# Kernel tuning notes

Measured on AMD Instinct MI355X. Metric: run time of the kernel, lower is better.

The kernel has to match this reference:

```python
"""Hybrid YOCO-style decoder trunk: differential-attention layers, then forgetting-attention layers sharing one K/V.

Inputs:
  x         (BATCH, SEQ, D_MODEL) float32   residual-stream input
  p         (DEPTH, BATCH, SEQ, 256) float32 per-layer input embeddings
  positions (BATCH, SEQ) int32              token positions (rotary)
  plus all learned parameters (see setup_inputs).
Output:
  (BATCH, SEQ, D_MODEL) final-RMSNorm'd residual stream.
"""
import math
import jax, jax.numpy as jnp
from jax import lax

D_MODEL = 1024
BATCH = 4
SEQ = 8192
DEPTH = 4

PLE_DIM = 256
N_A_LAYERS = DEPTH // 2
N_B_LAYERS = DEPTH - N_A_LAYERS
DIFF_HEAD_DIM = 64
DIFF_HEADS = D_MODEL // (2 * DIFF_HEAD_DIM)
FOX_HEAD_DIM = 64
FOX_HEADS = D_MODEL // FOX_HEAD_DIM
D_FF = 4 * D_MODEL
ROT_DIM = DIFF_HEAD_DIM // 4
ROPE_THETA = 500000.0
BLOCK_Q = 128
RMS_EPS = 1e-6


def _rms_norm(x, gain):
    xf = x.astype(jnp.float32)
    y = xf * lax.rsqrt(jnp.mean(xf * xf, axis=-1, keepdims=True) + RMS_EPS)
    return (y * gain.astype(jnp.float32)).astype(x.dtype)


def _rope_tables(positions, dtype):
    inv_freq = 1.0 / (ROPE_THETA ** (jnp.arange(0, ROT_DIM, 2, dtype=jnp.float32) / ROT_DIM))
    ang = positions.astype(jnp.float32)[..., None] * inv_freq
    return jnp.cos(ang).astype(dtype), jnp.sin(ang).astype(dtype)


def _partial_rope(x, cos, sin):
    cos = cos[:, :, None, None, :]
    sin = sin[:, :, None, None, :]
    half = ROT_DIM // 2
    x1 = x[..., :half]
    x2 = x[..., half:ROT_DIM]
    return jnp.concatenate([x1 * cos - x2 * sin, x2 * cos + x1 * sin, x[..., ROT_DIM:]], axis=-1)


def _to_blocks(t):
    b, s = t.shape[:2]
    t = t.reshape((b, s // BLOCK_Q, BLOCK_Q) + t.shape[2:])
    return jnp.moveaxis(t, 1, 0)


def _from_blocks(t):
    t = jnp.moveaxis(t, 0, 1)
    return t.reshape((t.shape[0], t.shape[1] * t.shape[2]) + t.shape[3:])


def _causal_mask(blk, s):
    q_idx = blk * BLOCK_Q + jnp.arange(BLOCK_Q)
    return jnp.arange(s)[None, :] <= q_idx[:, None]


def _diff_attention(hn, w_qkv, lam_params, subln_gain, w_o, cos, sin, layer_idx):
    """Differential attention: (softmax(Q1K1^T) - lambda softmax(Q2K2^T)) V, per-head RMSNorm."""
    b, s, _ = hn.shape
    q, k, v = jnp.split(hn @ w_qkv, 3, axis=-1)
    q = _partial_rope(q.reshape(b, s, DIFF_HEADS, 2, DIFF_HEAD_DIM), cos, sin)
    k = _partial_rope(k.reshape(b, s, DIFF_HEADS, 2, DIFF_HEAD_DIM), cos, sin)
    v = v.reshape(b, s, DIFF_HEADS, 2 * DIFF_HEAD_DIM)
    lam_init = 0.8 - 0.6 * math.exp(-0.3 * layer_idx)
    lp = lam_params.astype(jnp.float32)
    lam = jnp.exp(jnp.sum(lp[0] * lp[1])) - jnp.exp(jnp.sum(lp[2] * lp[3])) + lam_init
    scale = DIFF_HEAD_DIM ** -0.5

    def block(args):
        qb, blk = args
        sc = jnp.einsum('bqhcd,bkhcd->bhcqk', qb, k).astype(jnp.float32) * scale
        sc = jnp.where(_causal_mask(blk, s), sc, -jnp.inf)
        pr = jax.nn.softmax(sc, axis=-1)
        a = pr[:, :, 0] - lam * pr[:, :, 1]
        return jnp.einsum('bhqk,bkhe->bqhe', a.astype(v.dtype), v)

    o = _from_blocks(lax.map(block, (_to_blocks(q), jnp.arange(s // BLOCK_Q))))
    o = _rms_norm(o, subln_gain) * (1.0 - lam_init)
    return o.reshape(b, s, -1) @ w_o


def _fox_shared_kv(h, kv_norm, kv_w, kv_b_f):
    """Shared K, V and cumulative log forget gates, computed once from the stream after the last A layer."""
    b, s, _ = h.shape
    proj = _rms_norm(h, kv_norm) @ kv_w
    k = proj[..., :D_MODEL].reshape(b, s, FOX_HEADS, FOX_HEAD_DIM)
    v = proj[..., D_MODEL:2 * D_MODEL].reshape(b, s, FOX_HEADS, FOX_HEAD_DIM)
    f_logit = (proj[..., 2 * D_MODEL:] + kv_b_f).astype(jnp.float32)
    c = jnp.cumsum(jax.nn.log_sigmoid(f_logit), axis=1)
    return k, v, c


def _fox_attention(hn, w_q, w_o, k, v, c):
    """Forgetting attention: softmax(q k^T / sqrt(d) + c[t] - c[s]) v, causal, no rotary."""
    b, s, _ = hn.shape
    q = (hn @ w_q).reshape(b, s, FOX_HEADS, FOX_HEAD_DIM)
    scale = FOX_HEAD_DIM ** -0.5
    c_k = jnp.moveaxis(c, 1, 2)

    def block(args):
        qb, cq, blk = args
        sc = jnp.einsum('bqhd,bkhd->bhqk', qb, k).astype(jnp.float32) * scale
        sc = sc + jnp.moveaxis(cq, 1, 2)[..., :, None] - c_k[:, :, None, :]
        sc = jnp.where(_causal_mask(blk, s), sc, -jnp.inf)
        pr = jax.nn.softmax(sc, axis=-1)
        return jnp.einsum('bhqk,bkhd->bqhd', pr.astype(v.dtype), v)

    o = _from_blocks(lax.map(block, (_to_blocks(q), _to_blocks(c), jnp.arange(s // BLOCK_Q))))
    return o.reshape(b, s, -1) @ w_o


def setup_inputs(seed: int = 0) -> dict:
    key = jax.random.key(seed)
    ks = jax.random.split(key, 24)

    def nrm(k, shape, scale):
        return jax.random.normal(k, shape, jnp.float32) * scale

    def gain(k, shape):
        return 1.0 + 0.01 * jax.random.normal(k, shape, jnp.float32)

    offsets = jax.random.randint(ks[2], (BATCH, 1), 0, 4096, dtype=jnp.int32)
    positions = (offsets + jnp.arange(SEQ, dtype=jnp.int32)[None, :]).astype(jnp.int32)
    return {
        "x": nrm(ks[0], (BATCH, SEQ, D_MODEL), 1.0),
        "p": nrm(ks[1], (DEPTH, BATCH, SEQ, PLE_DIM), 1.0),
        "positions": positions,
        "a_attn_norm": gain(ks[3], (N_A_LAYERS, D_MODEL)),
        "a_w_qkv": nrm(ks[4], (N_A_LAYERS, D_MODEL, 3 * D_MODEL), D_MODEL ** -0.5),
        "a_lambda": nrm(ks[5], (N_A_LAYERS, 4, DIFF_HEAD_DIM), 0.1),
        "a_subln": gain(ks[6], (N_A_LAYERS, 2 * DIFF_HEAD_DIM)),
        "a_w_o": nrm(ks[7], (N_A_LAYERS, D_MODEL, D_MODEL), D_MODEL ** -0.5),
        "kv_norm": gain(ks[8], (D_MODEL,)),
        "kv_w": nrm(ks[9], (D_MODEL, 2 * D_MODEL + FOX_HEADS), D_MODEL ** -0.5),
        "kv_b_f": jax.random.uniform(ks[10], (FOX_HEADS,), jnp.float32, 1.0, 5.0),
        "b_attn_norm": gain(ks[11], (N_B_LAYERS, D_MODEL)),
        "b_w_q": nrm(ks[12], (N_B_LAYERS, D_MODEL, D_MODEL), D_MODEL ** -0.5),
        "b_w_o": nrm(ks[13], (N_B_LAYERS, D_MODEL, D_MODEL), D_MODEL ** -0.5),
        "mlp_norm": gain(ks[14], (DEPTH, D_MODEL)),
        "mlp_w1": nrm(ks[15], (DEPTH, D_MODEL, D_FF), D_MODEL ** -0.5),
        "mlp_w2": nrm(ks[16], (DEPTH, D_FF, D_MODEL), D_FF ** -0.5),
        "ple_gate_norm": gain(ks[17], (DEPTH, D_MODEL)),
        "ple_gate_w": nrm(ks[18], (DEPTH, D_MODEL, D_MODEL), D_MODEL ** -0.5),
        "ple_w": nrm(ks[19], (DEPTH, PLE_DIM, D_MODEL), PLE_DIM ** -0.5),
        "final_norm": gain(ks[20], (D_MODEL,)),
    }


def reference(x, p, positions, a_attn_norm, a_w_qkv, a_lambda, a_subln, a_w_o, kv_norm, kv_w, kv_b_f,
              b_attn_norm, b_w_q, b_w_o, mlp_norm, mlp_w1, mlp_w2, ple_gate_norm, ple_gate_w, ple_w,
              final_norm):
    cos, sin = _rope_tables(positions, x.dtype)
    h = x
    for i in range(DEPTH):
        if i < N_A_LAYERS:
            h = h + _diff_attention(_rms_norm(h, a_attn_norm[i]), a_w_qkv[i], a_lambda[i], a_subln[i],
                                    a_w_o[i], cos, sin, i)
        else:
            j = i - N_A_LAYERS
            if j == 0:
                k_sh, v_sh, c_sh = _fox_shared_kv(h, kv_norm, kv_w, kv_b_f)
            h = h + _fox_attention(_rms_norm(h, b_attn_norm[j]), b_w_q[j], b_w_o[j], k_sh, v_sh, c_sh)
        hn = _rms_norm(h, mlp_norm[i])
        h = h + jnp.square(jax.nn.relu(hn @ mlp_w1[i])) @ mlp_w2[i]
        gate = jax.nn.sigmoid(_rms_norm(h, ple_gate_norm[i]) @ ple_gate_w[i])
        h = h + (p[i] @ ple_w[i]) * gate
    return _rms_norm(h, final_norm)
```

## Files before the change

### kernel.hip

```cpp
#include <hip/hip_runtime.h>
#include <cstdio>
#include <cstdint>
namespace pg8 {
#define PG8_LAS __attribute__((address_space(3)))
typedef unsigned short bf16_t;
typedef short bf16x8 __attribute__((ext_vector_type(8)));
typedef float f32x4 __attribute__((ext_vector_type(4)));
typedef unsigned u32x4 __attribute__((ext_vector_type(4)));
constexpr int BM = 256, BK = 64, HALF = 128, HTB = HALF * BK * 2  , STAGE_BYTES = 8 * HTB, NXCD = 8, WGM = 8;

__host__ __device__ __forceinline__ int lds_byte(int r, int c) { const int st = (r >> 4) * 2 + (c >> 5), rr = r & 15, cc = c & 31, ob = rr * 64 + cc * 2; return st * 1024 + (ob ^ (((ob >> 9) & 1) << 5)); }
__host__ __device__ __forceinline__ void stage_rc(int b, int& R, int& C) { const int st = b / 1024, sb = b % 1024, swz = sb ^ (((sb >> 9) & 1) << 5); R = (st >> 1) * 16 + swz / 64; C = (st & 1) * 32 + (swz % 64) / 2; }
__host__ __device__ __forceinline__ int perm32(int rho) { const int n = rho >> 4, i = rho & 15; return 8 * (i >> 2) + 4 * n + (i & 3); }

struct Unit { int pm, pn; };
struct Gemm { const bf16_t* A; const bf16_t* Bt; int M, N, K; };

struct StaticOrder {
    int nM, nN, nwg, G, c;
    __host__ __device__ void init(int M, int N, int G_, int c_) { nM = M / BM; nN = N / BM; nwg = nM * nN; G = G_; c = c_; }
    __host__ __device__ bool next(int i, Unit& u) const {
        const long L = (long)i * G + c; if (L >= nwg) return false;
        int wgid = (int)L; { const int q = nwg / NXCD, r = nwg % NXCD, xcd = wgid % NXCD, off = wgid / NXCD; wgid = (xcd < r ? xcd * (q + 1) : r * (q + 1) + (xcd - r) * q) + off; }
        const int nig = WGM * nN, gid = wgid / nig, fm = gid * WGM, gsz = (nM - fm) < WGM ? (nM - fm) : WGM;
// ... 380 lines not shown
    if constexpr(BIAS){ binit(C0,C1,bp0+(t)*256,nm); SBAR(); } \
    VRD(0); SBAR(); float sacc=(P0[0]+P0[1]); \
    GAPA(C0=__builtin_amdgcn_mfma_f32_32x32x16_bf16(kf[0],qr[0],BIAS?C0:negm,0,0,0), P0[2],P0[3],P0[4],P0[5],     pw0[0]=PKW(P0,0), pw0[1]=PKW(P0,2), pw0); \
    VRD(4); SBAR(); GAPA(C1=__builtin_amdgcn_mfma_f32_32x32x16_bf16(kf[1],qr[0],BIAS?C1:negm,0,0,0), P0[6],P0[7],P0[8],P0[9],     pw0[2]=PKW(P0,4), pw0[3]=PKW(P0,6), pw0); \
    VRD(1); SBAR(); GAPA(C0=__builtin_amdgcn_mfma_f32_32x32x16_bf16(kf[2],qr[1],C0,0,0,0),   P0[10],P0[11],P0[12],P0[13], pw1[0]=PKW(P0,8), pw1[1]=PKW(P0,10), pw1); \
    VRD(5); SBAR(); GAPA(C1=__builtin_amdgcn_mfma_f32_32x32x16_bf16(kf[3],qr[1],C1,0,0,0),   P0[14],P0[15],P1[0],P1[1],   pw1[2]=PKW(P0,12),pw1[3]=PKW(P0,14), pw1); \
    VRD(2); SBAR(); GAPA(C0=__builtin_amdgcn_mfma_f32_32x32x16_bf16(kf[4],qr[2],C0,0,0,0),   P1[2],P1[3],P1[4],P1[5],     pw2[0]=PKW(P1,0), pw2[1]=PKW(P1,2), pw2); \
    VRD(6); SBAR(); GAPA(C1=__builtin_amdgcn_mfma_f32_32x32x16_bf16(kf[5],qr[2],C1,0,0,0),   P1[6],P1[7],P1[8],P1[9],     pw2[2]=PKW(P1,4), pw2[3]=PKW(P1,6), pw2); \
    VRD(3); SBAR(); GAPA(C0=__builtin_amdgcn_mfma_f32_32x32x16_bf16(kf[6],qr[3],C0,0,0,0),   P1[10],P1[11],P1[12],P1[13], pw3[0]=PKW(P1,8), pw3[1]=PKW(P1,10), pw3); \
    VRD(7); SBAR(); GAPA(C1=__builtin_amdgcn_mfma_f32_32x32x16_bf16(kf[7],qr[3],C1,0,0,0),   P1[14],P1[15],0.f,0.f,       pw3[2]=PKW(P1,12),pw3[3]=PKW(P1,14), pw3); \
    l_reg+=sacc; \
    if(GK){DMA_K((t)+3,sl_cur);} if(GV){DMA_V((t)+1,sl_next);} \
    CMASK(C0,C1,t); \
    { float a=MX3(C0[0],C0[1],C1[0]),b=MX3(C0[2],C0[3],C1[1]); a=MX3(a,C1[2],C1[3]); \
      _Pragma("unroll") for(int r=4;r<16;r+=4){a=MX3(a,C0[r],C0[r+1]);b=MX3(b,C0[r+2],C0[r+3]);a=MX3(a,C1[r],C1[r+1]);b=MX3(b,C1[r+2],C1[r+3]);} \
      float rm=__builtin_fmaxf(a,b); { auto rr=__builtin_amdgcn_permlane32_swap(__float_as_uint(rm),__float_as_uint(rm),false,false); rm=__builtin_fmaxf(__uint_as_float(rr[0]),__uint_as_float(rr[1])); } \
      resc=false; \
      if(__builtin_expect(__any(rm>(float)THRL),0)){ const float dl=__builtin_fmaxf(rm,0.f); mhat+=dl; \
        _Pragma("unroll") for(int r=0;r<16;++r){C0[r]-=dl;C1[r]-=dl;} \
        if constexpr(BIAS){ nm=cqv-mhat; } else { _Pragma("unroll") for(int r=0;r<16;++r)negm[r]=-mhat; asm volatile("":"+v"(negm)); } \
        const float f=__builtin_amdgcn_exp2f(-dl); l_reg*=f; if(hi==0)wsf[r32]=f; resc=true; } } \
    SBAR(); \
    GAPB(o[0]=__builtin_amdgcn_mfma_f32_32x32x16_bf16(PAF(0),VFR(0),o[0],0,0,0), C0,0); \
    GAPB(o[1]=__builtin_amdgcn_mfma_f32_32x32x16_bf16(PAF(0),VFR(4),o[1],0,0,0), C0,4); \
    KRD(GL,0); GAPB(o[0]=__builtin_amdgcn_mfma_f32_32x32x16_bf16(PAF(1),VFR(1),o[0],0,0,0), C0,8); \
    KRD(GL,1); GAPB(o[1]=__builtin_amdgcn_mfma_f32_32x32x16_bf16(PAF(1),VFR(5),o[1],0,0,0), C0,12); \
    KRD(GL,2); GAPB(o[0]=__builtin_amdgcn_mfma_f32_32x32x16_bf16(PAF(2),VFR(2),o[0],0,0,0), C1,0); \
    KRD(GL,3); GAPB(o[1]=__builtin_amdgcn_mfma_f32_32x32x16_bf16(PAF(2),VFR(6),o[1],0,0,0), C1,4); \
    GAPB(o[0]=__builtin_amdgcn_mfma_f32_32x32x16_bf16(PAF(3),VFR(3),o[0],0,0,0), C1,8); \
    GAPB(o[1]=__builtin_amdgcn_mfma_f32_32x32x16_bf16(PAF(3),VFR(7),o[1],0,0,0), C1,12); \
    }while(0)
  int t=1;
  #undef CMASK
  #define CMASK(P0,P1,t) do{}while(0)
  for(;t+5<NT;t+=2){
    STEP(pB0,pB1,pA0,pA1,t,true,true,true);     WAIT_BAR(2); RESC(); ROT();
    STEP(pA0,pA1,pB0,pB1,t+1,true,true,true);   WAIT_BAR(2); RESC(); ROT();
  }
  #undef CMASK
  #define CMASK(P0,P1,t) do{int jb_=(t)-(NT-4); if(jb_>=0)cmask(P0,P1,jb_,qrel,hi);}while(0)
  #define ENDW(tt) do{ if((tt)+3<NT){WAIT_BAR(2);} else if((tt)+2<NT){WAIT_BAR(1);} else {WAIT_BAR(0);} }while(0)
  for(;t+1<NT;t+=2){
    STEP(pB0,pB1,pA0,pA1,t,(t+3<NT),(t+1<NT),(t+1<NT));       ENDW(t);   RESC(); ROT();
    STEP(pA0,pA1,pB0,pB1,t+1,(t+4<NT),(t+2<NT),(t+2<NT));     ENDW(t+1); RESC(); ROT();
  }
  STEP(pB0,pB1,pA0,pA1,NT-1,false,false,false); RESC();
  { float sacc=pB0[0]+pB0[1]; _Pragma("unroll") for(int r=2;r<16;++r)sacc+=pB0[r]; _Pragma("unroll") for(int r=0;r<16;++r)sacc+=pB1[r]; l_reg+=sacc;
    pw0=(u32x4){PKW(pB0,0),PKW(pB0,2),PKW(pB0,4),PKW(pB0,6)};pw1=(u32x4){PKW(pB0,8),PKW(pB0,10),PKW(pB0,12),PKW(pB0,14)};pw2=(u32x4){PKW(pB1,0),PKW(pB1,2),PKW(pB1,4),PKW(pB1,6)};pw3=(u32x4){PKW(pB1,8),PKW(pB1,10),PKW(pB1,12),PKW(pB1,14)};
    SBAR(); pv(o,vb0+sl_cur,PAF(0),PAF(1),PAF(2),PAF(3)); }
  #undef PKW
  #undef PAF
  #undef VFR
  #undef PIN
  #undef MX3
  #undef GAPA
  #undef GAPB
  #undef EX
  #undef VRD
  #undef KRD
  #undef STEP
  #undef ENDW
  {auto rr=__builtin_amdgcn_permlane32_swap(__float_as_uint(l_reg),__float_as_uint(l_reg),false,false);l_reg=__uint_as_float(rr[0])+__uint_as_float(rr[1]);}
  if(hi==0)wsf[32+r32]=l_reg;asm volatile("s_waitcnt lgkmcnt(0)":::"memory");
  float rli[16];
  #pragma unroll
  for(int r=0;r<16;++r)rli[r]=__builtin_amdgcn_rcpf(wsf[32+crow(r,hi)]);
  bf16*Ow=O+(rowbase+q0+wid*QBLK)*DM+co;
  { bf16*stg=(bf16*)(shm+LDS_OST)+wid*2048;
    #pragma unroll
    for(int r=0;r<16;++r){const int orow=crow(r,hi);
      #pragma unroll
      for(int d0=0;d0<2;++d0)stg[orow*64+d0*32+r32]=__float2bfloat16(o[d0][r]*rli[r]);}
    asm volatile("s_waitcnt lgkmcnt(0)":::"memory");
    #pragma unroll
    for(int i=0;i<4;++i){const int row=i*8+(lane>>3),ch=lane&7; const u32x4 v=*(const u32x4*)(stg+row*64+ch*8); ATTN_STORE16(Ow+(long)row*DM+ch*8,v);} }
  asm volatile("s_waitcnt lgkmcnt(0)\n\ts_barrier":::"memory");
  #undef DMA_K
  #undef DMA_V
  #undef CMASK
  #undef START
  #undef RESC
  #undef ROT
}
constexpr int ATTN_LDS_BYTES=LDS_BYTES;
#undef SBAR
#undef WAIT_BAR
}
#include <hip/hip_cooperative_groups.h>
namespace cg = cooperative_groups;
#ifndef MK_SPLIT
#define MK_SPLIT 0
#endif
constexpr int NWAVES = 8;
constexpr int BATCH = 4, SEQ = 8192, T = BATCH * SEQ, D = 1024, FF = 4096, PLE = 256, DEPTH = 4, NFH = 16;
constexpr int TH = T / 2;
constexpr size_t MiB = 1u << 20;
constexpr size_t WS_ROWSS = 8 * MiB;
constexpr size_t WS_CS = 2 * MiB;
constexpr size_t WS_FLOG = 4 * MiB;
constexpr size_t WS_CK = 6 * MiB;
constexpr size_t W_QKV = 16 * MiB;
constexpr size_t W_O = 23 * MiB;
constexpr size_t W_1 = 25 * MiB;
constexpr size_t W_2 = 33 * MiB;
constexpr size_t W_PLE = 41 * MiB;
constexpr size_t W_G = 42 * MiB;
constexpr size_t WS_HBX = 48 * MiB, WS_HBY = 112 * MiB, WS_R1 = 176 * MiB, WS_PL = 432 * MiB, WS_END = 496 * MiB;
constexpr int RING_BYTES = 131072, LDS_BYTES = 147456;
static_assert(attn_body::ATTN_LDS_BYTES <= RING_BYTES, "attention LDS");

#define GAS __attribute__((address_space(1)))
#define LAS __attribute__((address_space(3)))
typedef unsigned short bf16;
typedef unsigned v4u __attribute__((ext_vector_type(4)));
typedef float f32x4 __attribute__((ext_vector_type(4)));
#define LDS_WAIT() asm volatile("s_waitcnt lgkmcnt(0)" ::: "memory")
__device__ __forceinline__ unsigned f2bf(float f) { unsigned u = __builtin_bit_cast(unsigned, f); return (u + 0x7fffu + ((u >> 16) & 1u)) >> 16; }
__device__ __forceinline__ unsigned pk2(float lo, float hi) { return f2bf(lo) | (f2bf(hi) << 16); }
__device__ __forceinline__ float wave_sum(float v) {
    v += pg8::lane_xor<1>(v); v += pg8::lane_xor<2>(v); v += pg8::lane_xor<4>(v); v += pg8::lane_xor<8>(v); v += pg8::lane_xor<16>(v);
    return pg8::half_sum(v);
}

constexpr int N_PHASES = 1 + 9 + 9 + 9 + 8 + 1;
enum { K_PRO = 0, K_QKVA, K_ATTA, K_COMB, K_QKVB, K_SCAN, K_ATTB, K_RES, K_W1, K_GATE, K_FIN };
struct Args { const float* in[21]; float* out; unsigned char* ws; float inv_freq[8]; int ph_lo, ph_hi; int prog[N_PHASES + 1]; };

#define CAS __attribute__((address_space(4)))
struct Frame { LAS unsigned char* lds; int tid, lane, wave, vcu, G; const CAS Args* a; };

__device__ __forceinline__ void transpose_item(const float* W, int ldw, int coff, int ncols, int K, const float* gain, bf16* WT, int row_off, LAS float* scr, int item, int nblk, int lane) {
    const int kb = item / nblk, nb = item % nblk, k0 = 64 * kb, n0 = 32 * nb;
#pragma unroll 8
    for (int i = 0; i < 32; ++i) { const int kk = 2 * i + (lane >> 5), n = n0 + (lane & 31);
        float v = (n < ncols) ? W[(size_t)(k0 + kk) * ldw + coff + n] : 0.f; if (gain) v *= gain[k0 + kk]; scr[kk * 33 + (lane & 31)] = v; }
    LDS_WAIT(); asm volatile("" ::: "memory");
    const int c = lane & 7;
#pragma unroll
    for (int j = 0; j < 4; ++j) { const int n = (lane >> 3) + 8 * j; const LAS float* s = scr + (8 * c) * 33 + n;
        v4u o; o.x = pk2(s[0 * 33], s[1 * 33]); o.y = pk2(s[2 * 33], s[3 * 33]); o.z = pk2(s[4 * 33], s[5 * 33]); o.w = pk2(s[6 * 33], s[7 * 33]);
        *(GAS v4u*)(WT + (size_t)(row_off + n0 + n) * K + k0 + 8 * c) = o; }
    LDS_WAIT(); asm volatile("" ::: "memory");
}

__device__ __forceinline__ void convert_layer(Frame& F, int L) {
    const CAS Args& A = *F.a; unsigned char* ws = A.ws;
    LAS float* scr = (LAS float*)(F.lds + F.wave * 16384);
    const int gw = F.vcu * NWAVES + F.wave, NGW = F.G * NWAVES;
    bf16* Wqkv = (bf16*)(ws + W_QKV); bf16* Wo = (bf16*)(ws + W_O); bf16* W1 = (bf16*)(ws + W_1); bf16* W2 = (bf16*)(ws + W_2); bf16* Wp = (bf16*)(ws + W_PLE); bf16* Wg = (bf16*)(ws + W_G + (size_t)(L & 1) * 2 * MiB);
    const bool isA = L < 2; const int j = L - 2;
    const int I_QKV = isA ? 16 * 96 : 16 * 32, I_KV = (!isA && j == 0) ? 16 * 64 : 0, I_F = (!isA && j == 0) ? 16 : 0, I_O = 16 * 32, I_1 = 16 * 128, I_2 = 64 * 32, I_G = 16 * 32, I_P = 4 * 32;
    const int NIT = I_QKV + I_KV + I_F + I_O + I_1 + I_2 + I_G + I_P;
    for (int it = gw; it < NIT; it += NGW) {
        int r = it;
        if (r < I_QKV) { if (isA) transpose_item(A.in[4] + (size_t)L * D * 3 * D, 3 * D, 0, 3 * D, D, A.in[3] + L * D, Wqkv, 0, scr, r, 96, F.lane);
                         else transpose_item(A.in[12] + (size_t)j * D * D, D, 0, D, D, A.in[11] + j * D, Wqkv, 0, scr, r, 32, F.lane); continue; } r -= I_QKV;
        if (r < I_KV) { transpose_item(A.in[9], 2 * D + NFH, 0, 2 * D, D, A.in[8], Wqkv, D, scr, r, 64, F.lane); continue; } r -= I_KV;
        if (r < I_F) { transpose_item(A.in[9], 2 * D + NFH, 2 * D, NFH, D, A.in[8], Wqkv, 3 * D, scr, r, 1, F.lane); continue; } r -= I_F;
        if (r < I_O) { transpose_item(isA ? A.in[7] + (size_t)L * D * D : A.in[13] + (size_t)j * D * D, D, 0, D, D, nullptr, Wo, 0, scr, r, 32, F.lane); continue; } r -= I_O;
        if (r < I_1) { transpose_item(A.in[15] + (size_t)L * D * FF, FF, 0, FF, D, A.in[14] + L * D, W1, 0, scr, r, 128, F.lane); continue; } r -= I_1;
        if (r < I_2) { transpose_item(A.in[16] + (size_t)L * FF * D, D, 0, D, FF, nullptr, W2, 0, scr, r, 32, F.lane); continue; } r -= I_2;
        if (r < I_G) { transpose_item(A.in[18] + (size_t)L * D * D, D, 0, D, D, A.in[17] + L * D, Wg, 0, scr, r, 32, F.lane); continue; } r -= I_G;
        transpose_item(A.in[19] + (size_t)L * PLE * D, D, 0, D, PLE, nullptr, Wp, 0, scr, r, 32, F.lane);
    }
}

__device__ __forceinline__ void sincos_red(double r, float& s, float& c) {
    const double r2 = r * r;
    double sp = -1.0 / 51090942171709440000.0;
    sp = sp * r2 + 1.0 / 121645100408832000.0;
    sp = sp * r2 - 1.0 / 355687428096000.0;
    sp = sp * r2 + 1.0 / 1307674368000.0;
    sp = sp * r2 - 1.0 / 6227020800.0;
    sp = sp * r2 + 1.0 / 39916800.0;
    sp = sp * r2 - 1.0 / 362880.0;
    sp = sp * r2 + 1.0 / 5040.0;
    sp = sp * r2 - 1.0 / 120.0;
    sp = sp * r2 + 1.0 / 6.0;
    sp = sp * r2 - 1.0;
    s = (float)(-(sp * r));
    double cp = 1.0 / 1124000727777607680000.0;
    cp = cp * r2 - 1.0 / 2432902008176640000.0;
    cp = cp * r2 + 1.0 / 6402373705728000.0;
    cp = cp * r2 - 1.0 / 20922789888000.0;
    cp = cp * r2 + 1.0 / 87178291200.0;
    cp = cp * r2 - 1.0 / 479001600.0;
    cp = cp * r2 + 1.0 / 3628800.0;
    cp = cp * r2 - 1.0 / 40320.0;
    cp = cp * r2 + 1.0 / 720.0;
    cp = cp * r2 - 1.0 / 24.0;
    cp = cp * r2 + 0.5;
    c = (float)(1.0 - cp * r2);
}

__device__ __forceinline__ void p0_prologue(Frame& F) {
    const CAS Args& A = *F.a; unsigned char* ws = A.ws;
    const int gw = F.vcu * NWAVES + F.wave, NGW = F.G * NWAVES, gt = gw * 64 + F.lane, NGT = NGW * 64;
    float* rowss = (float*)(ws + WS_ROWSS);
    bf16* hbx = (bf16*)(ws + WS_HBX);
    for (int m = gw; m < T; m += NGW) {
        const GAS f32x4* xr = (const GAS f32x4*)(A.in[0] + (size_t)m * D) + F.lane; f32x4 v[4]; float s = 0.f;
#pragma unroll
        for (int j = 0; j < 4; ++j) { v[j] = xr[64 * j]; s += (v[j].x * v[j].x + v[j].y * v[j].y) + (v[j].z * v[j].z + v[j].w * v[j].w); }
        s = wave_sum(s); if (F.lane < 16) rowss[(size_t)m * 16 + F.lane] = (F.lane == 0) ? s : 0.f;
        GAS unsigned long long* o8 = (GAS unsigned long long*)(hbx + (size_t)m * D) + F.lane;
#pragma unroll
        for (int j = 0; j < 4; ++j) o8[64 * j] = (unsigned long long)pk2(v[j].x, v[j].y) | ((unsigned long long)pk2(v[j].z, v[j].w) << 32);
    }
    float* cs = (float*)(ws + WS_CS); const int* pos = (const int*)A.in[2];
    for (int i = gt; i < T * 8; i += NGT) { const int row = i >> 3, jj = i & 7;
        const float ang = (float)pos[row] * A.inv_freq[jj]; const double a = (double)ang;
        const double n = __builtin_rint(a * 0.15915494309189535); const double r = __builtin_fma(-n, 6.283185307179586, a) - n * 2.4492935982947064e-16;
        float s, c; sincos_red(r, s, c); cs[row * 16 + jj] = c; cs[row * 16 + 8 + jj] = s; }
}

__device__ __forceinline__ void convert_p(Frame& F, int L, bf16* pb) {
    const CAS Args& A = *F.a; const int gt = (F.vcu * NWAVES + F.wave) * 64 + F.lane, NGT = F.G * NWAVES * 64;
    const GAS f32x4* src = (const GAS f32x4*)(A.in[1] + (size_t)L * T * PLE); GAS v4u* dst = (GAS v4u*)pb;
    for (int i = gt; i < T * PLE / 8; i += NGT) { const f32x4 a = src[2 * i], b = src[2 * i + 1]; v4u o; o.x = pk2(a.x, a.y); o.y = pk2(a.z, a.w); o.z = pk2(b.x, b.y); o.w = pk2(b.z, b.w); dst[i] = o; }
}

__device__ __forceinline__ void scan_phase(Frame& F) {
    unsigned char* ws = F.a->ws; const float* flog = (const float*)(ws + WS_FLOG); float* ck = (float*)(ws + WS_CK);
    LAS float* wtot = (LAS float*)F.lds;
    for (int bh = blockIdx.x; bh < BATCH * NFH; bh += F.G) { const int b = bh >> 4, h = bh & 15, t0 = F.tid * 16;
        float v0, v1, v2, v3, v4, v5, v6, v7, v8, v9, v10, v11, v12, v13, v14, v15;
        const float* src = flog + ((size_t)b * SEQ + t0) * 16 + h;
        v0 = src[0]; v1 = v0 + src[16]; v2 = v1 + src[32]; v3 = v2 + src[48]; v4 = v3 + src[64]; v5 = v4 + src[80]; v6 = v5 + src[96]; v7 = v6 + src[112];
        v8 = v7 + src[128]; v9 = v8 + src[144]; v10 = v9 + src[160]; v11 = v10 + src[176]; v12 = v11 + src[192]; v13 = v12 + src[208]; v14 = v13 + src[224]; v15 = v14 + src[240];
        float incl = v15, tot = v15;
#define BSTEP(M) { const float pt = pg8::lane_xor<M>(tot); if (F.lane & M) incl += pt; tot += pt; }
        BSTEP(1) BSTEP(2) BSTEP(4) BSTEP(8) BSTEP(16)
#undef BSTEP
        { const float lowtot = __builtin_bit_cast(float, __builtin_amdgcn_readlane(__builtin_bit_cast(int, tot), 0)); if (F.lane & 32) incl += lowtot; }
        if (F.lane == 63) wtot[F.wave] = incl;
        LDS_WAIT(); __syncthreads();
        float base = incl - v15;
        for (int w = 0; w < F.wave; ++w) base += wtot[w];
        const float L2E = 1.4426950408889634f;
        f32x4* dst = (f32x4*)(ck + (size_t)bh * SEQ + t0);
        dst[0] = (f32x4){(v0 + base) * L2E, (v1 + base) * L2E, (v2 + base) * L2E, (v3 + base) * L2E};
        dst[1] = (f32x4){(v4 + base) * L2E, (v5 + base) * L2E, (v6 + base) * L2E, (v7 + base) * L2E};
        dst[2] = (f32x4){(v8 + base) * L2E, (v9 + base) * L2E, (v10 + base) * L2E, (v11 + base) * L2E};
        dst[3] = (f32x4){(v12 + base) * L2E, (v13 + base) * L2E, (v14 + base) * L2E, (v15 + base) * L2E};
        __syncthreads();
    }
}

__device__ __forceinline__ void combine_phase(Frame& F, int L, const bf16* O1, const bf16* O2, bf16* On) {
    const CAS Args& A = *F.a; const int gw = F.vcu * NWAVES + F.wave, NGW = F.G * NWAVES;
    const float lam_init = (L == 0) ? 0.2f : 0.35550906759096924f;
    const float* lp = A.in[5] + L * 4 * 64;
    const float s1 = wave_sum(lp[F.lane] * lp[64 + F.lane]), s2 = wave_sum(lp[128 + F.lane] * lp[192 + F.lane]);
    const float lam = expf(s1) - expf(s2) + lam_init;
    const float* gp = A.in[6] + L * 128 + 16 * (F.lane & 7);
    const f32x4 g0 = *(const f32x4*)gp, g1 = *(const f32x4*)(gp + 4), g2 = *(const f32x4*)(gp + 8), g3 = *(const f32x4*)(gp + 12);
    const float post = 1.0f - lam_init;
    for (int row = gw; row < T; row += NGW) {
        const size_t off = (size_t)row * D + 16 * F.lane;
        const v4u a0 = *(const GAS v4u*)(O1 + off), a1 = *(const GAS v4u*)(O1 + off + 8), b0 = *(const GAS v4u*)(O2 + off), b1 = *(const GAS v4u*)(O2 + off + 8);
        float o[16];
#define CB(k, aw, bw) o[2 * (k)] = __builtin_bit_cast(float, (aw) << 16) - lam * __builtin_bit_cast(float, (bw) << 16); o[2 * (k) + 1] = __builtin_bit_cast(float, (aw) & 0xffff0000u) - lam * __builtin_bit_cast(float, (bw) & 0xffff0000u);
        CB(0, a0.x, b0.x) CB(1, a0.y, b0.y) CB(2, a0.z, b0.z) CB(3, a0.w, b0.w) CB(4, a1.x, b1.x) CB(5, a1.y, b1.y) CB(6, a1.z, b1.z) CB(7, a1.w, b1.w)
#undef CB
        float ss = 0.f;
#pragma unroll
        for (int k = 0; k < 16; ++k) ss += o[k] * o[k];
        ss += pg8::lane_xor<1>(ss); ss += pg8::lane_xor<2>(ss); ss += pg8::lane_xor<4>(ss);
        const float rs = __builtin_amdgcn_rsqf(ss * (1.0f / 128.0f) + 1e-6f) * post;
        v4u w0, w1;
        w0.x = pk2(o[0] * rs * g0.x, o[1] * rs * g0.y); w0.y = pk2(o[2] * rs * g0.z, o[3] * rs * g0.w); w0.z = pk2(o[4] * rs * g1.x, o[5] * rs * g1.y); w0.w = pk2(o[6] * rs * g1.z, o[7] * rs * g1.w);
        w1.x = pk2(o[8] * rs * g2.x, o[9] * rs * g2.y); w1.y = pk2(o[10] * rs * g2.z, o[11] * rs * g2.w); w1.z = pk2(o[12] * rs * g3.x, o[13] * rs * g3.y); w1.w = pk2(o[14] * rs * g3.z, o[15] * rs * g3.w);
        *(GAS v4u*)(On + off) = w0; *(GAS v4u*)(On + off + 8) = w1;
    }
}

__device__ __forceinline__ void final_phase(Frame& F, float* h) {
    const CAS Args& A = *F.a; const int gw = F.vcu * NWAVES + F.wave, NGW = F.G * NWAVES;
    const GAS f32x4* gp = (const GAS f32x4*)A.in[20] + F.lane;
    const f32x4 g0 = gp[0], g1 = gp[64], g2 = gp[128], g3 = gp[192];
    for (int m = gw; m < T; m += NGW) {
        GAS f32x4* xr = (GAS f32x4*)(h + (size_t)m * D) + F.lane;
        f32x4 v0 = xr[0], v1 = xr[64], v2 = xr[128], v3 = xr[192];
        float s = (v0.x * v0.x + v0.y * v0.y) + (v0.z * v0.z + v0.w * v0.w); s += (v1.x * v1.x + v1.y * v1.y) + (v1.z * v1.z + v1.w * v1.w);
        s += (v2.x * v2.x + v2.y * v2.y) + (v2.z * v2.z + v2.w * v2.w); s += (v3.x * v3.x + v3.y * v3.y) + (v3.z * v3.z + v3.w * v3.w);
        const float rs = 1.0f / sqrtf(wave_sum(s) * (1.0f / D) + 1e-6f);
        xr[0] = v0 * rs * g0; xr[64] = v1 * rs * g1; xr[128] = v2 * rs * g2; xr[192] = v3 * rs * g3;
    }
}

template <bool BIAS> __device__ __forceinline__ void attn_phase(Frame& F, const bf16* Q, const bf16* K, const bf16* V, bf16* O1, bf16* O2, const float* ck) {
    using abf = attn_body::bf16;
    const int nslot = (BIAS ? BATCH * 16 : BATCH * 32) * 8;
    for (int sl = F.vcu; sl < nslot; sl += F.G) { const int bhv = sl >> 3, s = sl & 7;
        for (int k = 0; k < 4; ++k) { const int qb = (k == 0) ? s : (k == 1) ? 15 - s : (k == 2) ? 16 + s : 31 - s;
            if constexpr (BIAS) { const int b = bhv >> 4, h = bhv & 15;
                attn_body::attn_unit<8, true>(b, h * 64, h * 64, h * 64, h * 64, qb, (const abf*)Q, (const abf*)K, (const abf*)V, (abf*)O1, ck + (size_t)bhv * SEQ, (char*)F.lds);
            } else { const int b = bhv >> 5, vh = bhv & 31, h = vh >> 2, c = (vh >> 1) & 1, half = vh & 1;
                attn_body::attn_unit<8, false>(b, (2 * h + c) * 64, (2 * h + c) * 64, h * 128 + half * 64, h * 128 + half * 64, qb, (const abf*)Q, (const abf*)K, (const abf*)V, (abf*)(c ? O2 : O1), nullptr, (char*)F.lds); }
        }
    }
}

__global__ void __launch_bounds__(NWAVES * 64, 2) yoco_fwd(Args args) {
    extern __shared__ __attribute__((aligned(16))) unsigned char lds[];
    cg::grid_group grid = cg::this_grid();
    using pg8::Gemm; using pg8::StaticOrder; using pg8::EpiQKV; using pg8::EpiRes; using pg8::EpiBf; using pg8::gemm_phase;
    const size_t E64 = 64 * MiB / 2;
    const int ph_lo = args.ph_lo, ph_hi = args.ph_hi;
    if (ph_lo == 0) {
        const CAS Args* ap = (const CAS Args*)__builtin_amdgcn_kernarg_segment_ptr(); asm volatile("" : "+s"(ap));
        Frame F; F.a = ap; F.lds = (LAS unsigned char*)lds;
        { int t_ = threadIdx.x; asm volatile("" : "+v"(t_)); F.tid = t_; F.lane = t_ & 63; F.wave = __builtin_amdgcn_readfirstlane(t_ >> 6); }
        int bx = blockIdx.x, G_ = gridDim.x; asm volatile("" : "+s"(bx), "+s"(G_)); F.G = G_; F.vcu = (G_ % 8 == 0) ? (bx % 8) * (G_ / 8) + bx / 8 : bx;
        p0_prologue(F);
    }
    for (int ph = ph_lo; ph < ph_hi; ++ph) {
        const CAS Args* ap = (const CAS Args*)__builtin_amdgcn_kernarg_segment_ptr(); asm volatile("" : "+s"(ap));
        Frame F; F.a = ap; F.lds = (LAS unsigned char*)lds;
#define FRESH_TID() do { int t_ = threadIdx.x; asm volatile("" : "+v"(t_)); F.tid = t_; F.lane = t_ & 63; F.wave = __builtin_amdgcn_readfirstlane(t_ >> 6); } while (0)
        int bx = blockIdx.x, G_ = gridDim.x; asm volatile("" : "+s"(bx), "+s"(G_)); F.G = G_; F.vcu = (G_ % 8 == 0) ? (bx % 8) * (G_ / 8) + bx / 8 : bx;
        const int code = ap->prog[ph], kind = code & 255, L = (code >> 8) & 255, hf = (code >> 16) & 1, w2 = (code >> 17) & 1;
        unsigned char* ws = ap->ws; LAS unsigned char* ring = F.lds;
        float* rowss = (float*)(ws + WS_ROWSS); float* h = ap->out;
        bf16* hbX = (bf16*)(ws + WS_HBX); bf16* hbY = (bf16*)(ws + WS_HBY); bf16* R1 = (bf16*)(ws + WS_R1);
        int conv = -1;
        switch (kind) {
        case K_PRO: conv = 0; break;
        case K_QKVA: { Gemm g{hbX, (bf16*)(ws + W_QKV), T, 3 * D, D}; StaticOrder S; S.init(T, 3 * D, F.G, bx);
            EpiQKV<0> E{R1, E64, 2 * E64, rowss + (size_t)((3 * L) & 3) * T * 16, (const float*)(ws + WS_CS), nullptr, nullptr};
            gemm_phase<EpiQKV<0>, StaticOrder, PG8_ALIGN, PG8_SP2>(ring, g, S, E); } break;
        case K_ATTA: attn_phase<false>(F, R1, R1 + E64, R1 + 2 * E64, hbX, hbY, nullptr); break;
        case K_COMB: FRESH_TID(); combine_phase(F, L, hbX, hbY, R1 + 3 * E64); break;
        case K_QKVB: { const int N = (L == 2) ? 3 * D + 256 : D; Gemm g{hbX, (bf16*)(ws + W_QKV), T, N, D}; StaticOrder S; S.init(T, N, F.G, bx);
            EpiQKV<1> E{R1, 2 * E64, 3 * E64, rowss + (size_t)((3 * L) & 3) * T * 16, nullptr, (float*)(ws + WS_FLOG), ap->in[10]};
            gemm_phase<EpiQKV<1>, StaticOrder, PG8_ALIGN, PG8_SP2>(ring, g, S, E); } break;
        case K_SCAN: FRESH_TID(); scan_phase(F); break;
        case K_ATTB: attn_phase<true>(F, R1, R1 + 2 * E64, R1 + 3 * E64, R1, nullptr, (const float*)(ws + WS_CK)); break;
        case K_RES: {
            Gemm g{w2 ? R1 : (L < 2 ? R1 + 3 * E64 : R1), (bf16*)(ws + (w2 ? W_2 : W_O)), w2 ? TH : T, D, w2 ? FF : D}; StaticOrder S; S.init(g.M, D, F.G, bx);
            EpiRes<0> E{(!w2 && L == 0) ? ap->in[0] : h, h, w2 ? hbY : hbX, rowss + (size_t)((3 * L + 1 + w2) & 3) * T * 16, nullptr, nullptr, w2 ? hf * TH : 0};
            gemm_phase<EpiRes<0>, StaticOrder, PG8_ALIGN, PG8_SP2>(ring, g, S, E);
            if (!w2) { FRESH_TID(); convert_p(F, L, hbY); } } break;
        case K_W1: { { Gemm g{hbX + (size_t)hf * TH * D, (bf16*)(ws + W_1), TH, FF, D}; StaticOrder S; S.init(TH, FF, F.G, bx);
                EpiBf<1> E{R1, FF, rowss + (size_t)((3 * L + 1) & 3) * T * 16, hf * TH};
                gemm_phase<EpiBf<1>, StaticOrder, PG8_ALIGN, PG8_SP2>(ring, g, S, E); }
            if (hf == 0) { Gemm g2{hbY, (bf16*)(ws + W_PLE), T, D, PLE}; StaticOrder S2; S2.init(T, D, F.G, bx);
                EpiBf<0> E2{(bf16*)(ws + WS_PL), D, nullptr, 0};
                gemm_phase<EpiBf<0>, StaticOrder, PG8_ALIGN, PG8_SP2>(ring, g2, S2, E2); } } break;
        case K_GATE: { Gemm g{hbY, (bf16*)(ws + W_G + (size_t)(L & 1) * 2 * MiB), T, D, D}; StaticOrder S; S.init(T, D, F.G, bx);
            EpiRes<1> E{h, h, hbX, rowss + (size_t)((3 * L + 3) & 3) * T * 16, rowss + (size_t)((3 * L + 2) & 3) * T * 16, (const bf16*)(ws + WS_PL), 0};
            gemm_phase<EpiRes<1>, StaticOrder, PG8_ALIGN, PG8_SP2>(ring, g, S, E);
            if (L + 1 < DEPTH) conv = L + 1; } break;
        default: FRESH_TID(); final_phase(F, h); break;
        }
        if (conv >= 0) { FRESH_TID(); convert_layer(F, conv); }
        if (ph + 1 < ph_hi) grid.sync();
    }
}

static void build_prog(int* prog) {
    int n = 0; prog[n++] = K_PRO;
    for (int L = 0; L < DEPTH; ++L) {
        if (L < 2) { prog[n++] = K_QKVA | L << 8; prog[n++] = K_ATTA | L << 8; prog[n++] = K_COMB | L << 8; }
        else { prog[n++] = K_QKVB | L << 8; if (L == 2) prog[n++] = K_SCAN | L << 8; prog[n++] = K_ATTB | L << 8; }
        prog[n++] = K_RES | L << 8;
        for (int hf = 0; hf < 2; ++hf) { prog[n++] = K_W1 | L << 8 | hf << 16; prog[n++] = K_RES | L << 8 | hf << 16 | 1 << 17; }
        prog[n++] = K_GATE | L << 8;
    }
    prog[n++] = K_FIN;
    if (n != N_PHASES) fprintf(stderr, "build_prog: %d phases, N_PHASES %d\n", n, N_PHASES);
    while (n < N_PHASES + 1) prog[n++] = K_FIN;
}

extern "C" void kernel_launch(void* const* d_in, const int* in_sizes, int n_in, void* d_out, int out_size, void* d_ws, size_t ws_size, hipStream_t stream) {
    static int grid = 0;
    if (grid == 0) {
        if (n_in != 21 || out_size != T * D || ws_size < WS_END) { fprintf(stderr, "kernel_launch: unexpected problem (n_in %d out %d ws %zu)\n", n_in, out_size, ws_size); grid = -1; return; }
        int dev = 0, cus = 0, per_cu = 0;
        if (hipGetDevice(&dev) != hipSuccess || hipDeviceGetAttribute(&cus, hipDeviceAttributeMultiprocessorCount, dev) != hipSuccess) { grid = -1; return; }
        if (hipFuncSetAttribute((const void*)yoco_fwd, hipFuncAttributeMaxDynamicSharedMemorySize, LDS_BYTES) != hipSuccess) { fprintf(stderr, "kernel_launch: hipFuncSetAttribute failed\n"); grid = -1; return; }
        if (hipOccupancyMaxActiveBlocksPerMultiprocessor(&per_cu, (const void*)yoco_fwd, NWAVES * 64, LDS_BYTES) != hipSuccess || per_cu < 1) { fprintf(stderr, "kernel_launch: occupancy query says %d\n", per_cu); per_cu = 1; }
        (void)hipGetLastError();
        grid = cus;
    }
    if (grid < 0) return;
    Args a{};
    for (int i = 0; i < 21; ++i) a.in[i] = (const float*)d_in[i];
    a.out = (float*)d_out; a.ws = (unsigned char*)d_ws;
    for (int j = 0; j < 8; ++j) { const float p = powf(500000.0f, (float)(2 * j) / 16.0f); a.inv_freq[j] = 1.0f / p; }
    build_prog(a.prog);
#if MK_SPLIT
    for (int p = 0; p < N_PHASES; ++p) { a.ph_lo = p; a.ph_hi = p + 1; hipLaunchKernelGGL(yoco_fwd, dim3(grid), dim3(NWAVES * 64), LDS_BYTES, stream, a); }
#else
    a.ph_lo = 0; a.ph_hi = N_PHASES;
    void* kargs[] = {&a};
    const hipError_t e = hipLaunchCooperativeKernel((const void*)yoco_fwd, dim3(grid), dim3(NWAVES * 64), kargs, LDS_BYTES, stream);
    if (e != hipSuccess) fprintf(stderr, "kernel_launch: cooperative launch failed: %s (grid %d)\n", hipGetErrorString(e), grid);
#endif
}
```

Measured before the change: 9.256 ms.

## Replace cooperative grid.sync with hierarchical per-XCD atomic barrier

Replaces the cooperative-groups grid sync between phases (after the first phase) with a two-level barrier. Blocks first gather on a per-XCD counter, then one representative per XCD joins a top-level counter, and release is signalled back through per-XCD generation words. The aim is to cut cross-die atomic traffic and barrier latency across the many phase boundaries of the persistent kernel. It adds a memset of the control region before launch and spin loops with timeout escape, which risk correctness problems if the workspace offset at zero overlaps other data or if the memory fences are insufficient.

```diff
diff --git a/kernel.hip b/kernel.hip
--- a/kernel.hip
+++ b/kernel.hip
@@ -706,12 +706,85 @@
     }
 }
 
+#define XB_TMO      128
+#define XB_XCNT(j)  (256  + 64 * (j))
+#define XB_XSUB(j)  (1280 + 64 * (j))
+#define XB_XGEN(j)  (2304 + 64 * (j))
+#define XB_TOP      3328
+#define XB_TOPGEN   3392
+#define XCD_BAR_WORDS 3456
+#define XB_SPIN_CAP (1u << 18)
+
+__device__ __forceinline__ unsigned xb_ld(unsigned* p)              { return __hip_atomic_load(p, __ATOMIC_RELAXED, __HIP_MEMORY_SCOPE_AGENT); }
+__device__ __forceinline__ unsigned xb_add(unsigned* p, unsigned v) { return __hip_atomic_fetch_add(p, v, __ATOMIC_RELAXED, __HIP_MEMORY_SCOPE_AGENT); }
+__device__ __forceinline__ unsigned xb_xcc_id() { return (unsigned)__builtin_amdgcn_s_getreg((3 << 11) | 20) & 0xFu; }
+#define XB_SPIN(cond, bar) do { unsigned _sp = 0; while (cond) { __builtin_amdgcn_s_sleep(1); \
+    if ((++_sp & 255u) == 0u) { if (xb_ld(&(bar)[XB_TMO])) break; if (_sp > XB_SPIN_CAP) { atomicAdd(&(bar)[XB_TMO], 1u); break; } } } } while (0)
+
+struct XcdBarrier {
+    unsigned* bar; unsigned x;
+    volatile LAS unsigned* st;
+};
+
+__device__ __forceinline__ XcdBarrier xcd_barrier_post(unsigned* bar, volatile LAS unsigned* st) {
+    XcdBarrier b; b.bar = bar; b.x = xb_xcc_id(); b.st = st;
+    if (threadIdx.x == 0) (void)xb_add(&bar[XB_XCNT(b.x)], 1u);
+    return b;
+}
+__device__ __forceinline__ void xcd_barrier_complete(unsigned* bar, unsigned x, unsigned& nloc, unsigned& nx) {
+    const unsigned G = gridDim.x * gridDim.y * gridDim.z;
+    unsigned sum, cnt, mine, sp = 0u;
+    for (;;) {
+        sum = 0u; cnt = 0u; mine = 0u;
+#pragma unroll
+        for (unsigned j = 0; j < 16; ++j) { const unsigned c = xb_ld(&bar[XB_XCNT(j)]); sum += c; cnt += (c > 0u) ? 1u : 0u; mine = (j == x) ? c : mine; }
+        if (sum == G) break;
+        __builtin_amdgcn_s_sleep(1);
+        if ((++sp & 255u) == 0u) { if (xb_ld(&bar[XB_TMO])) break; if (sp > XB_SPIN_CAP) { atomicAdd(&bar[XB_TMO], 1u); break; } }
+    }
+    nloc = mine > 0u ? mine : 1u; nx = cnt > 0u ? cnt : 1u;
+}
+
+__device__ __forceinline__ void xcd_barrier(const XcdBarrier& b) {
+    asm volatile("s_waitcnt vmcnt(0)" ::: "memory");
+    __syncthreads();
+    if (threadIdx.x == 0) {
+        unsigned* bar = b.bar;
+        __builtin_amdgcn_s_waitcnt(0);
+        unsigned nloc = b.st[0], nx = b.st[1];
+        if (nloc == 0u) { xcd_barrier_complete(bar, b.x, nloc, nx); b.st[0] = nloc; b.st[1] = nx; }
+        const unsigned old = xb_add(&bar[XB_XSUB(b.x)], 1u);
+        const unsigned gen = old / nloc;
+        if (old + 1u == (gen + 1u) * nloc) {
+            __builtin_amdgcn_fence(__ATOMIC_RELEASE, "agent");
+            asm volatile("s_waitcnt vmcnt(0)" ::: "memory");
+            const unsigned og = xb_add(&bar[XB_TOP], 1u);
+            const unsigned tg = og / nx;
+            if (og + 1u == (tg + 1u) * nx) xb_add(&bar[XB_TOPGEN], 1u);
+            else XB_SPIN(xb_ld(&bar[XB_TOPGEN]) == tg, bar);
+            __builtin_amdgcn_fence(__ATOMIC_ACQUIRE, "agent");
+            xb_add(&bar[XB_XGEN(b.x)], 1u);
+            asm volatile("s_waitcnt vmcnt(0)" ::: "memory");
+        } else {
+            XB_SPIN(xb_ld(&bar[XB_XGEN(b.x)]) == gen, bar);
+            __builtin_amdgcn_fence(__ATOMIC_ACQUIRE, "agent");
+            asm volatile("s_waitcnt vmcnt(0)" ::: "memory");
+        }
+    }
+    __syncthreads();
+}
+
+constexpr size_t WS_CTL = 0, CTL_ZERO_BYTES = 16384;
+constexpr int LDSCTL_OFF = RING_BYTES;
 __global__ void __launch_bounds__(NWAVES * 64, 2) yoco_fwd(Args args) {
     extern __shared__ __attribute__((aligned(16))) unsigned char lds[];
     cg::grid_group grid = cg::this_grid();
     using pg8::Gemm; using pg8::StaticOrder; using pg8::EpiQKV; using pg8::EpiRes; using pg8::EpiBf; using pg8::gemm_phase;
     const size_t E64 = 64 * MiB / 2;
     const int ph_lo = args.ph_lo, ph_hi = args.ph_hi;
+    if (threadIdx.x < 64) ((LAS unsigned*)((LAS unsigned char*)lds + LDSCTL_OFF))[threadIdx.x] = 0u;
+    __syncthreads();
+    if (ph_hi - ph_lo > 1 && threadIdx.x == 0) (void)xb_add((unsigned*)(args.ws + WS_CTL) + XB_XCNT(xb_xcc_id()), 1u);
     if (ph_lo == 0) {
         const CAS Args* ap = (const CAS Args*)__builtin_amdgcn_kernarg_segment_ptr(); asm volatile("" : "+s"(ap));
         Frame F; F.a = ap; F.lds = (LAS unsigned char*)lds;
@@ -759,7 +832,10 @@
         default: FRESH_TID(); final_phase(F, h); break;
         }
         if (conv >= 0) { FRESH_TID(); convert_layer(F, conv); }
-        if (ph + 1 < ph_hi) grid.sync();
+        if (ph + 1 < ph_hi) {
+            if (ph == ph_lo) grid.sync();
+            else { XcdBarrier xb; xb.bar = (unsigned*)(ap->ws + WS_CTL); xb.x = xb_xcc_id(); xb.st = (volatile LAS unsigned*)((LAS unsigned char*)lds + LDSCTL_OFF + 32); xcd_barrier(xb); }
+        }
     }
 }
 
@@ -798,6 +874,7 @@
     for (int p = 0; p < N_PHASES; ++p) { a.ph_lo = p; a.ph_hi = p + 1; hipLaunchKernelGGL(yoco_fwd, dim3(grid), dim3(NWAVES * 64), LDS_BYTES, stream, a); }
 #else
     a.ph_lo = 0; a.ph_hi = N_PHASES;
+    (void)hipMemsetAsync((char*)d_ws + WS_CTL, 0, CTL_ZERO_BYTES, stream);
     void* kargs[] = {&a};
     const hipError_t e = hipLaunchCooperativeKernel((const void*)yoco_fwd, dim3(grid), dim3(NWAVES * 64), kargs, LDS_BYTES, stream);
     if (e != hipSuccess) fprintf(stderr, "kernel_launch: cooperative launch failed: %s (grid %d)\n", hipGetErrorString(e), grid);
```

Result: faster. 8.748 ms (-5.5%).
